# Performance work log

Measured on AMD Instinct MI355X. Metric: run time of the kernel, lower is better.

The kernel has to match this reference:

```python
"""Hybrid bidirectional encoder trunk: DEPTH post-norm (DeepNorm) layers run on two request groups with shared weights.

Per layer: half-step SwiGLU FFN -> parallel token mixers [windowed GQA with sink | dilated mixture attention | memory cross-attention]
merged by per-channel sigmoid gates + one output projection -> half-step SwiGLU FFN. Each sublayer: x <- LN(alpha*x + f(x)).
Inputs: x_prompt (BATCH, SEQ, D_MODEL), x_sample (DEC_BATCH, DEC_SEQ, D_MODEL), mem_prompt (BATCH, 256, D_MODEL),
mem_sample (DEC_BATCH, 256, D_MODEL), per-layer weights stacked on a leading DEPTH axis.
Outputs: (y_prompt (BATCH, SEQ, D_MODEL), y_sample (DEC_BATCH, DEC_SEQ, D_MODEL)).
"""
import jax, jax.numpy as jnp
from jax import lax
import numpy as np

D_MODEL = 1024
BATCH = 16
SEQ = 2048
DEPTH = 2
DEC_BATCH = 4
DEC_SEQ = 8192

HEAD_DIM = 64
A_HEADS = 8
A_KV_HEADS = 2
A_GROUP = A_HEADS // A_KV_HEADS
A_RADIUS = 128
B_HEADS = 8
B_CONFIGS = ((128, 1), (512, 4), (2048, 16))
M_HEADS = 4
M_HEAD_DIM = 128
N_MEM = 256
N_BRANCH = 3
BRANCH_WIDTH = 512
D_FF = 2816
LN_EPS = 1e-5
ALPHA = (2 * DEPTH) ** 0.25
BETA = (8 * DEPTH) ** -0.25
NEG_INF = -1e30

QA_COLS = A_HEADS * HEAD_DIM
KVA_COLS = 2 * A_KV_HEADS * HEAD_DIM
QKVB_COLS = 3 * B_HEADS * HEAD_DIM
QM_COLS = M_HEADS * M_HEAD_DIM
GATE_COLS = N_BRANCH * D_MODEL
IN_COLS = QA_COLS + KVA_COLS + QKVB_COLS + QM_COLS + GATE_COLS


def _alibi_slopes(n):
    return jnp.asarray(2.0 ** (-8.0 * np.arange(1, n + 1) / n), dtype=jnp.float32)


def _layer_norm(x, g, b):
    xf = x.astype(jnp.float32)
    mu = xf.mean(-1, keepdims=True)
    var = jnp.square(xf - mu).mean(-1, keepdims=True)
    return ((xf - mu) * lax.rsqrt(var + LN_EPS) * g.astype(jnp.float32) + b.astype(jnp.float32)).astype(x.dtype)


def _swiglu(x, w_in, w_out):
    gate, up = jnp.split(x @ w_in, 2, axis=-1)
    return (jax.nn.silu(gate) * up) @ w_out


def _banded_attention(q, k, v, radius, slopes, dist_scale, sink=None):
    """q: (B, L, Hkv, G, dh); k, v: (B, L, Hkv, dh). Query t attends keys s with |t-s| <= radius.
    ALiBi bias -slope * dist_scale * |t-s|; optional per-head sink logit (Hkv, G) in the denominator.
    Returns out (B, L, Hkv, G, dh) float32 and lse = log sum_s exp(score) (B, L, Hkv, G)."""
    bsz, length, n_kv, grp, dh = q.shape
    blk = radius
    nb = -(-length // blk)
    pad = nb * blk - length
    qb = jnp.pad(q, ((0, 0), (0, pad), (0, 0), (0, 0), (0, 0))).reshape(bsz, nb, blk, n_kv, grp, dh)

    def _blocks(t):
        tp = jnp.pad(t, ((0, 0), (blk, pad + blk), (0, 0), (0, 0))).reshape(bsz, nb + 2, blk, n_kv, dh)
        return jnp.concatenate([tp[:, :-2], tp[:, 1:-1], tp[:, 2:]], axis=2)

    kb, vb = _blocks(k), _blocks(v)
    s = jnp.einsum('bnqhgd,bnkhd->bnhgqk', qb, kb, preferred_element_type=jnp.float32) * (dh ** -0.5)
    qi = jnp.arange(blk)[:, None]
    ki = jnp.arange(3 * blk)[None, :]
    rel = ki - blk - qi
    dist = jnp.abs(rel).astype(jnp.float32) * dist_scale
    key_pos = jnp.arange(nb)[:, None, None] * blk - blk + ki[None]
    valid = (jnp.abs(rel)[None] <= radius) & (key_pos >= 0) & (key_pos < length)
    s = s - slopes[:, :, None, None] * dist
    s = jnp.where(valid[None, :, None, None], s, NEG_INF)
    m = s.max(-1)
    if sink is not None:
        m = jnp.maximum(m, sink[:, :, None])
    p = jnp.exp(s - m[..., None])
    denom = p.sum(-1)
    total = denom + jnp.exp(sink[:, :, None] - m) if sink is not None else denom
    o = jnp.einsum('bnhgqk,bnkhd->bnqhgd', p, vb.astype(jnp.float32))
    o = o / total.transpose(0, 1, 4, 2, 3)[..., None]
    o = o.reshape(bsz, nb * blk, n_kv, grp, dh)[:, :length]
    lse = (m + jnp.log(denom)).transpose(0, 1, 4, 2, 3).reshape(bsz, nb * blk, n_kv, grp)[:, :length]
    return o, lse


def _dilated_attention(q, k, v, slopes):
    """LongNet-style mixture of dilations, centred. q, k, v: (B, S, H, dh) -> (B, S, H, dh) float32."""
    bsz, seq, nh, dh = q.shape
    outs, lses = [], []
    for window, dil in B_CONFIGS:
        radius = window // (2 * dil)
        sub_len = seq // dil

        def _sub(t):
            return t.reshape(bsz, sub_len, dil, nh, dh).transpose(0, 2, 1, 3, 4).reshape(bsz * dil, sub_len, nh, dh)

        o, lse = _banded_attention(_sub(q)[:, :, :, None], _sub(k), _sub(v), radius, slopes[:, None], dil)
        outs.append(o.reshape(bsz, dil, sub_len, nh, dh).transpose(0, 2, 1, 3, 4).reshape(bsz, seq, nh, dh))
        lses.append(lse.reshape(bsz, dil, sub_len, nh).transpose(0, 2, 1, 3).reshape(bsz, seq, nh))
    w = jax.nn.softmax(jnp.stack(lses), axis=0)
    return jnp.einsum('cbsh,cbshd->bshd', w, jnp.stack(outs))


def _memory_attention(q, mem, w_mem_kv):
    """q: (B, S, M_HEADS, M_HEAD_DIM); mem: (B, N_MEM, D) -> (B, S, M_HEADS, M_HEAD_DIM) float32."""
    bsz, n_mem, _ = mem.shape
    km, vm = jnp.split(mem @ w_mem_kv, 2, axis=-1)
    km = km.reshape(bsz, n_mem, M_HEADS, M_HEAD_DIM)
    vm = vm.reshape(bsz, n_mem, M_HEADS, M_HEAD_DIM)
    s = jnp.einsum('bshd,bmhd->bhsm', q, km, preferred_element_type=jnp.float32) * (M_HEAD_DIM ** -0.5)
    p = jax.nn.softmax(s, axis=-1)
    return jnp.einsum('bhsm,bmhd->bshd', p, vm.astype(jnp.float32))


def _token_mix(x, mem, w_in, w_mem_kv, sink_a, w_branch, w_out):
    bsz, seq, _ = x.shape
    h = x @ w_in
    q_a, kv_a, qkv_b, q_m, gates = jnp.split(
        h, [QA_COLS, QA_COLS + KVA_COLS, QA_COLS + KVA_COLS + QKVB_COLS, QA_COLS + KVA_COLS + QKVB_COLS + QM_COLS], axis=-1)
    k_a, v_a = jnp.split(kv_a.reshape(bsz, seq, 2, A_KV_HEADS, HEAD_DIM), 2, axis=2)
    o_a, _ = _banded_attention(q_a.reshape(bsz, seq, A_KV_HEADS, A_GROUP, HEAD_DIM), k_a[:, :, 0], v_a[:, :, 0], A_RADIUS,
                               _alibi_slopes(A_HEADS).reshape(A_KV_HEADS, A_GROUP), 1,
                               sink=sink_a.astype(jnp.float32).reshape(A_KV_HEADS, A_GROUP))
    qkv_b = qkv_b.reshape(bsz, seq, 3, B_HEADS, HEAD_DIM)
    o_b = _dilated_attention(qkv_b[:, :, 0], qkv_b[:, :, 1], qkv_b[:, :, 2], _alibi_slopes(B_HEADS))
    o_m = _memory_attention(q_m.reshape(bsz, seq, M_HEADS, M_HEAD_DIM), mem, w_mem_kv)
    branches = jnp.stack([o_a.reshape(bsz, seq, BRANCH_WIDTH), o_b.reshape(bsz, seq, BRANCH_WIDTH),
                          o_m.reshape(bsz, seq, BRANCH_WIDTH)], axis=2).astype(x.dtype)
    proj = jnp.einsum('bsie,ied->bsid', branches, w_branch)
    g = jax.nn.sigmoid(gates).reshape(bsz, seq, N_BRANCH, D_MODEL)
    return (g * proj).sum(axis=2) @ w_out


def setup_inputs(seed: int = 0) -> dict:
    key = jax.random.key(seed)
    ks = jax.random.split(key, 20)
    f32 = jnp.float32

    def nrm(k, shape, scale):
        return jax.random.normal(k, shape, f32) * scale

    return {
        "x_prompt": nrm(ks[0], (BATCH, SEQ, D_MODEL), 1.0),
        "x_sample": nrm(ks[1], (DEC_BATCH, DEC_SEQ, D_MODEL), 1.0),
        "mem_prompt": nrm(ks[2], (BATCH, N_MEM, D_MODEL), 1.0),
        "mem_sample": nrm(ks[3], (DEC_BATCH, N_MEM, D_MODEL), 1.0),
        "ffn1_w_in": nrm(ks[4], (DEPTH, D_MODEL, 2 * D_FF), D_MODEL ** -0.5),
        "ffn1_w_out": nrm(ks[5], (DEPTH, D_FF, D_MODEL), BETA * D_FF ** -0.5),
        "ln1_g": 1.0 + nrm(ks[6], (DEPTH, D_MODEL), 0.02),
        "ln1_b": nrm(ks[7], (DEPTH, D_MODEL), 0.02),
        "w_in": nrm(ks[8], (DEPTH, D_MODEL, IN_COLS), D_MODEL ** -0.5),
        "w_mem_kv": nrm(ks[9], (DEPTH, D_MODEL, 2 * QM_COLS), D_MODEL ** -0.5),
        "sink_a": nrm(ks[10], (DEPTH, A_HEADS), 1.0),
        "w_branch": nrm(ks[11], (DEPTH, N_BRANCH, BRANCH_WIDTH, D_MODEL), BRANCH_WIDTH ** -0.5),
        "w_out": nrm(ks[12], (DEPTH, D_MODEL, D_MODEL), BETA * D_MODEL ** -0.5),
        "ln2_g": 1.0 + nrm(ks[13], (DEPTH, D_MODEL), 0.02),
        "ln2_b": nrm(ks[14], (DEPTH, D_MODEL), 0.02),
        "ffn2_w_in": nrm(ks[15], (DEPTH, D_MODEL, 2 * D_FF), D_MODEL ** -0.5),
        "ffn2_w_out": nrm(ks[16], (DEPTH, D_FF, D_MODEL), BETA * D_FF ** -0.5),
        "ln3_g": 1.0 + nrm(ks[17], (DEPTH, D_MODEL), 0.02),
        "ln3_b": nrm(ks[18], (DEPTH, D_MODEL), 0.02),
    }


def reference(x_prompt, x_sample, mem_prompt, mem_sample, ffn1_w_in, ffn1_w_out, ln1_g, ln1_b, w_in, w_mem_kv,
              sink_a, w_branch, w_out, ln2_g, ln2_b, ffn2_w_in, ffn2_w_out, ln3_g, ln3_b):
    def trunk(x, mem):
        for l in range(DEPTH):
            x = _layer_norm(ALPHA * x + 0.5 * _swiglu(x, ffn1_w_in[l], ffn1_w_out[l]), ln1_g[l], ln1_b[l])
            x = _layer_norm(ALPHA * x + _token_mix(x, mem, w_in[l], w_mem_kv[l], sink_a[l], w_branch[l], w_out[l]),
                            ln2_g[l], ln2_b[l])
            x = _layer_norm(ALPHA * x + 0.5 * _swiglu(x, ffn2_w_in[l], ffn2_w_out[l]), ln3_g[l], ln3_b[l])
        return x

    y_prompt = trunk(x_prompt, mem_prompt)
    y_sample = trunk(x_sample, mem_sample)
    return (y_prompt, y_sample)
```

## Files before the change

### kernel.hip

```cpp
#include <hip/hip_runtime.h>
#include <hip/hip_cooperative_groups.h>
#include <cstdio>
#include <cstdint>
namespace cg = cooperative_groups;

#define LAS __attribute__((address_space(3)))
typedef unsigned short bf16_t;
typedef short bf16x8 __attribute__((ext_vector_type(8)));
typedef short s16x4 __attribute__((ext_vector_type(4)));
typedef float f32x4 __attribute__((ext_vector_type(4)));
typedef float f32x2 __attribute__((ext_vector_type(2)));
typedef unsigned u32x4 __attribute__((ext_vector_type(4)));
typedef unsigned u32x2 __attribute__((ext_vector_type(2)));

constexpr int D = 1024, DFF = 2816, NLAYER = 2;
constexpr int TC = 16384;
constexpr int NCHUNK = 4;
constexpr int INC = 5888, PROJC = 2816, GATEC = 3072, BRC = 1536;
constexpr int NMEM = 256, MEMROWS = 5120;
constexpr float LN_EPS = 1e-5f;
constexpr float ALPHA = 1.41421356237309515f;
constexpr float LOG2E = 1.44269504088896341f;

constexpr size_t MiB = 1u << 20;
// ... 32 lines not shown
__device__ __forceinline__ unsigned cvt_pk_h(float lo, float hi) { const f16x2 v = {(_Float16)lo, (_Float16)hi}; return __builtin_bit_cast(unsigned, v); }
__device__ __forceinline__ float h_lo(unsigned u) { return (float)__builtin_bit_cast(f16x2, u)[0]; }
__device__ __forceinline__ float h_hi(unsigned u) { return (float)__builtin_bit_cast(f16x2, u)[1]; }
__device__ __forceinline__ float fast_exp2(float x) { return __builtin_amdgcn_exp2f(x); }
__device__ __forceinline__ float fast_rcp(float x) { return __builtin_amdgcn_rcpf(x); }
__device__ __forceinline__ float sigmoidf_fast(float v) { return fast_rcp(1.0f + fast_exp2(-LOG2E * v)); }
__device__ __forceinline__ float rowgrp_max(float m) {
    const auto r = __builtin_amdgcn_permlane16_swap(__float_as_uint(m), __float_as_uint(m), false, false);
    const float a = fmaxf(__uint_as_float(r[0]), __uint_as_float(r[1]));
    const auto r2 = __builtin_amdgcn_permlane32_swap(__float_as_uint(a), __float_as_uint(a), false, false);
    return fmaxf(__uint_as_float(r2[0]), __uint_as_float(r2[1]));
}
__device__ __forceinline__ float rowgrp_sum(float m) {
    const auto r = __builtin_amdgcn_permlane16_swap(__float_as_uint(m), __float_as_uint(m), false, false);
    const float a = __uint_as_float(r[0]) + __uint_as_float(r[1]);
    const auto r2 = __builtin_amdgcn_permlane32_swap(__float_as_uint(a), __float_as_uint(a), false, false);
    return __uint_as_float(r2[0]) + __uint_as_float(r2[1]);
}
__device__ __forceinline__ float wave_sum(float v) {
#pragma unroll
    for (int o = 1; o < 64; o <<= 1) v += __shfl_xor(v, o);
    return v;
}

#define XB_TMO      128
#define XB_XCNT(j)  (256  + 64 * (j))
#define XB_XSUB(j)  (1280 + 64 * (j))
#define XB_XGEN(j)  (2304 + 64 * (j))
#define XB_TOP      3328
#define XB_TOPGEN   3392
#define XCD_BAR_WORDS 3456
#define XB_SPIN_CAP (1u << 18)

__device__ __forceinline__ unsigned xb_ld(unsigned* p)              { return __hip_atomic_load(p, __ATOMIC_RELAXED, __HIP_MEMORY_SCOPE_AGENT); }
__device__ __forceinline__ unsigned xb_add(unsigned* p, unsigned v) { return __hip_atomic_fetch_add(p, v, __ATOMIC_RELAXED, __HIP_MEMORY_SCOPE_AGENT); }
__device__ __forceinline__ unsigned xb_xcc_id() { return (unsigned)__builtin_amdgcn_s_getreg((3 << 11) | 20) & 0xFu; }
#define XB_SPIN(cond, bar) do { unsigned _sp = 0; while (cond) { __builtin_amdgcn_s_sleep(1); \
    if ((++_sp & 255u) == 0u) { if (xb_ld(&(bar)[XB_TMO])) break; if (_sp > XB_SPIN_CAP) { atomicAdd(&(bar)[XB_TMO], 1u); break; } } } } while (0)

struct XcdBarrier {
    unsigned* bar; unsigned x;
    volatile LAS unsigned* st;
};

__device__ __forceinline__ XcdBarrier xcd_barrier_post(unsigned* bar, volatile LAS unsigned* st) {
    XcdBarrier b; b.bar = bar; b.x = xb_xcc_id(); b.st = st;
    if (threadIdx.x == 0) (void)xb_add(&bar[XB_XCNT(b.x)], 1u);
    return b;
}
__device__ __forceinline__ void xcd_barrier_complete(unsigned* bar, unsigned x, unsigned& nloc, unsigned& nx) {
    const unsigned G = gridDim.x * gridDim.y * gridDim.z;
    unsigned sum, cnt, mine, sp = 0u;
    for (;;) {
        sum = 0u; cnt = 0u; mine = 0u;
#pragma unroll
        for (unsigned j = 0; j < 16; ++j) { const unsigned c = xb_ld(&bar[XB_XCNT(j)]); sum += c; cnt += (c > 0u) ? 1u : 0u; mine = (j == x) ? c : mine; }
        if (sum == G) break;
        __builtin_amdgcn_s_sleep(1);
        if ((++sp & 255u) == 0u) { if (xb_ld(&bar[XB_TMO])) break; if (sp > XB_SPIN_CAP) { atomicAdd(&bar[XB_TMO], 1u); break; } }
    }
    nloc = mine > 0u ? mine : 1u; nx = cnt > 0u ? cnt : 1u;
}

__device__ __forceinline__ void xcd_barrier(const XcdBarrier& b) {
    asm volatile("s_waitcnt vmcnt(0)" ::: "memory");
    __syncthreads();
    if (threadIdx.x == 0) {
        unsigned* bar = b.bar;
        __builtin_amdgcn_s_waitcnt(0);
        unsigned nloc = b.st[0], nx = b.st[1];
        if (nloc == 0u) { xcd_barrier_complete(bar, b.x, nloc, nx); b.st[0] = nloc; b.st[1] = nx; }
        const unsigned old = xb_add(&bar[XB_XSUB(b.x)], 1u);
        const unsigned gen = old / nloc;
        if (old + 1u == (gen + 1u) * nloc) {
            __builtin_amdgcn_fence(__ATOMIC_RELEASE, "agent");
            asm volatile("s_waitcnt vmcnt(0)" ::: "memory");
            const unsigned og = xb_add(&bar[XB_TOP], 1u);
            const unsigned tg = og / nx;
            if (og + 1u == (tg + 1u) * nx) xb_add(&bar[XB_TOPGEN], 1u);
            else XB_SPIN(xb_ld(&bar[XB_TOPGEN]) == tg, bar);
            __builtin_amdgcn_fence(__ATOMIC_ACQUIRE, "agent");
            xb_add(&bar[XB_XGEN(b.x)], 1u);
            asm volatile("s_waitcnt vmcnt(0)" ::: "memory");
        } else {
            XB_SPIN(xb_ld(&bar[XB_XGEN(b.x)]) == gen, bar);
            __builtin_amdgcn_fence(__ATOMIC_ACQUIRE, "agent");
            asm volatile("s_waitcnt vmcnt(0)" ::: "memory");
        }
    }
    __syncthreads();
}


namespace pg8 {
constexpr int BM = 256, BK = 64, HALF = 128, HTB = HALF * BK * 2, STAGE_BYTES = 8 * HTB, NXCD = 8, WGM = 4;
__host__ __device__ __forceinline__ int lds_byte(int r, int c) { const int st = (r >> 4) * 2 + (c >> 5), rr = r & 15, cc = c & 31, ob = rr * 64 + cc * 2; return st * 1024 + (ob ^ (((ob >> 9) & 1) << 5)); }
__host__ __device__ __forceinline__ void stage_rc(int b, int& R, int& C) { const int st = b / 1024, sb = b % 1024, swz = sb ^ (((sb >> 9) & 1) << 5); R = (st >> 1) * 16 + swz / 64; C = (st & 1) * 32 + (swz % 64) / 2; }
__host__ __device__ __forceinline__ int perm32(int rho) { const int n = rho >> 4, i = rho & 15; return 8 * (i >> 2) + 4 * n + (i & 3); }

struct Unit { int pm, pn, z; };
struct Gemm { const bf16_t* A; const bf16_t* Bt; int M, N, K, lda, ldb; size_t za, zb; };

struct Order {
    int nM, nN, nZ, nwg, G, c;
    __device__ void init(int M, int N, int nZ_, int G_, int c_) { nM = M / BM; nN = N / BM; nZ = nZ_; nwg = nM * nN; G = G_; c = c_; }
    __device__ bool next(int i, Unit& u) const {
        const int ti = i / nZ; u.z = i - ti * nZ;
        const long L = (long)ti * G + c; if (L >= nwg) return false;
        int wgid = (int)L; { const int q = nwg / NXCD, r = nwg % NXCD, xcd = wgid % NXCD, off = wgid / NXCD; wgid = (xcd < r ? xcd * (q + 1) : r * (q + 1) + (xcd - r) * q) + off; }
        const int nig = WGM * nN, gid = wgid / nig, fm = gid * WGM, gsz = (nM - fm) < WGM ? (nM - fm) : WGM;
        u.pm = fm + ((wgid % nig) % gsz); u.pn = (wgid % nig) / gsz; return true;
    }
};

template <class Epi>
__device__ __forceinline__ void gemm_phase(LAS unsigned char* lds, const Gemm g, const Order& S, const Epi& E) {
    int tid = threadIdx.x; asm volatile("" : "+v"(tid));
    const int wid = __builtin_amdgcn_readfirstlane(tid >> 6), lane = tid & 63, wr = wid >> 2, wc = wid & 3, fr = lane & 15, fq = lane >> 4;
    const int K = g.K, nt = K / BK;
    unsigned voffA[2], voffB[2];
#pragma unroll
    for (int i = 0; i < 2; ++i) { int R, C; stage_rc(tid * 16 + i * 8192, R, C); const int Rb = Epi::PERM ? ((R & ~31) + perm32(R & 31)) : R;
        voffA[i] = (unsigned)(R * g.lda + C) * 2u; voffB[i] = (unsigned)(Rb * g.ldb + C) * 2u; }
    const size_t kstep = (size_t)(BK * 2);
    const size_t hstepA = (size_t)HALF * g.lda * 2, hstepB = (size_t)HALF * g.ldb * 2;
    const unsigned ldsw = (unsigned)wid * 1024u;
    const int aoff = lds_byte(wr * 64 + fr, fq * 8), boff = lds_byte(wc * 32 + fr, fq * 8);
#define PG8_SA(b, h) (((b) * 2 + (h)) * HTB)
#define PG8_SB(b, h) ((4 + (b) * 2 + (h)) * HTB)
#define PG8_STAGE(bufoff, gbase, voff) do { _Pragma("unroll") for (int _i = 0; _i < 2; ++_i) \
        __builtin_amdgcn_global_load_lds((const unsigned*)((const char*)(gbase) + (voff)[_i]), (LAS unsigned*)(lds + (bufoff) + ldsw + _i * 8192), 16, 0, 0); } while (0)
#define PG8_LDA(dst, b, h) do { _Pragma("unroll") for (int m = 0; m < 4; ++m) _Pragma("unroll") for (int k = 0; k < 2; ++k) dst[m][k] = *(const LAS bf16x8*)(lds + PG8_SA(b, h) + aoff + m * 2048 + k * 1024); } while (0)
#define PG8_LDB(dst, b, h) do { _Pragma("unroll") for (int n = 0; n < 2; ++n) _Pragma("unroll") for (int k = 0; k < 2; ++k) dst[n][k] = *(const LAS bf16x8*)(lds + PG8_SB(b, h) + boff + n * 2048 + k * 1024); } while (0)
#define PG8_MMA(ai, bj, At, Bt) do { __builtin_amdgcn_s_setprio(1); _Pragma("unroll") for (int m = 0; m < 4; ++m) _Pragma("unroll") for (int n = 0; n < 2; ++n) _Pragma("unroll") for (int k = 0; k < 2; ++k) \
        acc[ai][bj][m][n] = __builtin_amdgcn_mfma_f32_16x16x32_bf16(Bt[n][k], At[m][k], acc[ai][bj][m][n], 0, 0, 0); __builtin_amdgcn_s_setprio(0); } while (0)
#define PG8_WAIT_V(n) asm volatile("s_waitcnt vmcnt(" #n ")" ::: "memory")
#define PG8_WAIT_L(n) asm volatile("s_waitcnt lgkmcnt(" #n ")" ::: "memory")
#define PG8_BAR __builtin_amdgcn_s_barrier()
#define PG8_SCHED __builtin_amdgcn_sched_barrier(0)
    Unit cur, nxt; int ui = 0;
    if (!S.next(0, cur)) return;
    f32x4 acc[2][2][4][2];
#pragma unroll
    for (int a = 0; a < 2; ++a)
#pragma unroll
        for (int b = 0; b < 2; ++b)
#pragma unroll
            for (int m = 0; m < 4; ++m)
#pragma unroll
                for (int n = 0; n < 2; ++n) acc[a][b][m][n] = (f32x4){0.f, 0.f, 0.f, 0.f};
    bf16x8 At[4][2], B0[2][2], B1[2][2];
    const char* cA = (const char*)(g.A + (size_t)cur.pm * BM * g.lda + (size_t)cur.z * g.za);
    const char* cB = (const char*)(g.Bt + (size_t)cur.pn * BM * g.ldb + (size_t)cur.z * g.zb);
    PG8_STAGE(PG8_SB(0, 0), cB, voffB); PG8_STAGE(PG8_SA(0, 0), cA, voffA); PG8_STAGE(PG8_SB(0, 1), cB + hstepB, voffB); PG8_STAGE(PG8_SA(0, 1), cA + hstepA, voffA);
    if (wr == 1) PG8_BAR;
    PG8_WAIT_V(4); PG8_BAR;
    PG8_STAGE(PG8_SB(1, 0), cB + kstep, voffB); PG8_STAGE(PG8_SA(1, 0), cA + kstep, voffA); PG8_STAGE(PG8_SB(1, 1), cB + hstepB + kstep, voffB);
    PG8_WAIT_V(6); PG8_BAR;
    for (;;) {
        const bool has_next = S.next(ui + 1, nxt);
        const char* nA = has_next ? (const char*)(g.A + (size_t)nxt.pm * BM * g.lda + (size_t)nxt.z * g.za) : cA;
        const char* nB = has_next ? (const char*)(g.Bt + (size_t)nxt.pn * BM * g.ldb + (size_t)nxt.z * g.zb) : cB;
        for (int t = 0; t < nt; t += 2) {
            const bool last = (t == nt - 2);
            const char* a1 = cA + (size_t)(t + 1) * kstep;
            const char* a2 = last ? nA : cA + (size_t)(t + 2) * kstep; const char* b2 = last ? nB : cB + (size_t)(t + 2) * kstep;
            const char* a3 = a2 + kstep; const char* b3 = b2 + kstep;
            PG8_LDB(B0, 0, 0); PG8_SCHED; PG8_LDA(At, 0, 0); PG8_STAGE(PG8_SA(1, 1), a1 + hstepA, voffA);
            PG8_WAIT_L(8); PG8_BAR; PG8_WAIT_L(0); PG8_MMA(0, 0, At, B0); PG8_BAR; PG8_SCHED;
            PG8_LDB(B1, 0, 1); PG8_STAGE(PG8_SB(0, 0), b2, voffB);
            PG8_BAR; PG8_WAIT_L(0); PG8_MMA(0, 1, At, B1); PG8_BAR;
            PG8_LDA(At, 0, 1); PG8_STAGE(PG8_SA(0, 0), a2, voffA);
            PG8_BAR; PG8_WAIT_L(0); PG8_MMA(1, 0, At, B0); PG8_BAR; PG8_SCHED;
            PG8_STAGE(PG8_SB(0, 1), b2 + hstepB, voffB);
            PG8_WAIT_V(6); PG8_BAR; PG8_MMA(1, 1, At, B1); PG8_BAR;
            PG8_LDB(B0, 1, 0); PG8_SCHED; PG8_LDA(At, 1, 0); PG8_STAGE(PG8_SA(0, 1), a2 + hstepA, voffA);
            PG8_WAIT_L(8); PG8_BAR; PG8_WAIT_L(0); PG8_MMA(0, 0, At, B0); PG8_BAR; PG8_SCHED;
            PG8_LDB(B1, 1, 1); PG8_STAGE(PG8_SB(1, 0), b3, voffB);
            PG8_BAR; PG8_WAIT_L(0); PG8_MMA(0, 1, At, B1); PG8_BAR;
            PG8_LDA(At, 1, 1); PG8_STAGE(PG8_SA(1, 0), a3, voffA);
            PG8_BAR; PG8_WAIT_L(0); PG8_MMA(1, 0, At, B0); PG8_BAR; PG8_SCHED;
            PG8_STAGE(PG8_SB(1, 1), b3 + hstepB, voffB);
            PG8_WAIT_V(6); PG8_BAR; PG8_MMA(1, 1, At, B1); PG8_BAR;
        }
        if constexpr (!Epi::AFTER_DRAIN) E(acc, cur, wr, wc, fr, fq);
        if (!has_next) break;
        if (!(Epi::KEEP_ACC && nxt.z != 0)) {
#pragma unroll
        for (int a = 0; a < 2; ++a)
#pragma unroll
            for (int b = 0; b < 2; ++b)
#pragma unroll
                for (int m = 0; m < 4; ++m)
#pragma unroll
                    for (int n = 0; n < 2; ++n) acc[a][b][m][n] = (f32x4){0.f, 0.f, 0.f, 0.f};
        }
        cur = nxt; cA = nA; cB = nB; ++ui;
    }
    PG8_WAIT_V(0);
    if (wr == 0) PG8_BAR;
    PG8_BAR;
    if constexpr (Epi::AFTER_DRAIN) E.fused(acc, cur, wr, wc, fr, fq, lds, wid, lane);
#undef PG8_SA
#undef PG8_SB
#undef PG8_STAGE
#undef PG8_LDA
#undef PG8_LDB
#undef PG8_MMA
#undef PG8_WAIT_V
#undef PG8_WAIT_L
#undef PG8_BAR
#undef PG8_SCHED
}

struct EpiSwiglu {
    static constexpr bool PERM = true, AFTER_DRAIN = false, KEEP_ACC = false;
    bf16_t* O; int ldc;
    __device__ __forceinline__ void operator()(const f32x4 (&acc)[2][2][4][2], const Unit& u, int wr, int wc, int fr, int fq) const {
        const int row0 = u.pm * BM + wr * 64 + fr, col0 = u.pn * HALF + wc * 32 + 8 * fq;
#pragma unroll
        for (int ai = 0; ai < 2; ++ai)
#pragma unroll
            for (int m = 0; m < 4; ++m) {
                bf16_t* rowp = O + (size_t)(row0 + ai * HALF + m * 16) * ldc + col0;
                float r[8];
#pragma unroll
                for (int n = 0; n < 2; ++n)
#pragma unroll
                    for (int j = 0; j < 4; ++j) { const float gv = acc[ai][0][m][n][j], uv = acc[ai][1][m][n][j]; r[n * 4 + j] = gv * uv * fast_rcp(1.0f + fast_exp2(-gv)); }
                u32x4 w; w.x = cvt_pk_bf16(r[0], r[1]); w.y = cvt_pk_bf16(r[2], r[3]); w.z = cvt_pk_bf16(r[4], r[5]); w.w = cvt_pk_bf16(r[6], r[7]);
                *(u32x4*)rowp = w;
            }
    }
};
struct EpiResidLN {
    static constexpr bool PERM = true, AFTER_DRAIN = true, KEEP_ACC = false;
    float* xout; bf16_t* X16; bf16_t* XB; const float* gam; const float* bet; float beta;
    unsigned long long* xbuf; unsigned* cnt; unsigned want;
    __device__ __forceinline__ void fused(f32x4 (&acc)[2][2][4][2], const Unit& u, int wr, int wc, int fr, int fq, LAS unsigned char* lds, int wid, int lane) const {
        LAS f32x2* P = (LAS f32x2*)lds;
        LAS f32x2* S = (LAS f32x2*)(lds + 8192);
        const int row0 = u.pm * BM + wr * 64 + fr, col0 = u.pn * BM + wc * 32 + 8 * fq;
        {
            u32x4 hw[2][2];
#pragma unroll
            for (int bj = 0; bj < 2; ++bj) hw[0][bj] = *(const u32x4*)(X16 + (size_t)row0 * D + col0 + bj * HALF);
#pragma unroll
            for (int gi = 0; gi < 8; ++gi) {
                const int ai = gi >> 2, m = gi & 3;
                if (gi + 1 < 8) { const int ai1 = (gi + 1) >> 2, m1 = (gi + 1) & 3;
#pragma unroll
                    for (int bj = 0; bj < 2; ++bj) hw[(gi + 1) & 1][bj] = *(const u32x4*)(X16 + (size_t)(row0 + ai1 * HALF + m1 * 16) * D + col0 + bj * HALF); }
                asm volatile("" ::: "memory");
#pragma unroll
                for (int bj = 0; bj < 2; ++bj) { const u32x4 h = hw[gi & 1][bj];
                    const f32x4 x0 = (f32x4){h_lo(h.x), h_hi(h.x), h_lo(h.y), h_hi(h.y)}, x1 = (f32x4){h_lo(h.z), h_hi(h.z), h_lo(h.w), h_hi(h.w)};
                    acc[ai][bj][m][0] = x0 * ALPHA + acc[ai][bj][m][0] * beta; acc[ai][bj][m][1] = x1 * ALPHA + acc[ai][bj][m][1] * beta; }
                asm volatile("" : "+v"(acc[ai][0][m][0]), "+v"(acc[ai][0][m][1]), "+v"(acc[ai][1][m][0]), "+v"(acc[ai][1][m][1]));
            }
        }
#pragma unroll
        for (int ai = 0; ai < 2; ++ai)
#pragma unroll
            for (int m = 0; m < 4; ++m) {
                float s = 0.f;
#pragma unroll
                for (int bj = 0; bj < 2; ++bj)
#pragma unroll
                    for (int n = 0; n < 2; ++n) { const f32x4 x = acc[ai][bj][m][n]; s += (x[0] + x[1]) + (x[2] + x[3]); }
                s = rowgrp_sum(s);
                const float mw = s * (1.0f / 64.0f); float q = 0.f;
#pragma unroll
                for (int bj = 0; bj < 2; ++bj)
#pragma unroll
                    for (int n = 0; n < 2; ++n) { const f32x4 d = acc[ai][bj][m][n] - mw; q += (d[0] * d[0] + d[1] * d[1]) + (d[2] * d[2] + d[3] * d[3]); }
                q = rowgrp_sum(q);
                if (fq == 0) P[(ai * HALF + wr * 64 + m * 16 + fr) * 4 + wc] = (f32x2){mw, q};
            }
        asm volatile("s_waitcnt lgkmcnt(0)" ::: "memory"); __builtin_amdgcn_s_barrier(); asm volatile("" ::: "memory");
        const int row = wid * 32 + (lane & 31);
        if (lane < 32) {
            const f32x2 a = P[row * 4 + 0], b = P[row * 4 + 1], c = P[row * 4 + 2], d = P[row * 4 + 3];
            const float mt = (a.x + b.x + c.x + d.x) * 0.25f;
            const float da = a.x - mt, db = b.x - mt, dc = c.x - mt, dd = d.x - mt;
            const float m2 = (a.y + b.y) + (c.y + d.y) + 64.0f * ((da * da + db * db) + (dc * dc + dd * dd));
            unsigned long long* slot = xbuf + ((size_t)((u.pm & 63) * BM + row) * 4 + u.pn);
            __hip_atomic_store(slot, ((unsigned long long)__float_as_uint(m2) << 32) | __float_as_uint(mt), __ATOMIC_RELAXED, __HIP_MEMORY_SCOPE_AGENT);
        }
        asm volatile("s_waitcnt vmcnt(0)" ::: "memory");
        if (lane == 0) __hip_atomic_fetch_add(cnt + 64 * (u.pm & 63), 1u, __ATOMIC_RELAXED, __HIP_MEMORY_SCOPE_AGENT);
        if (wid == 0) {
            unsigned spins = 0;
            while ((unsigned)__builtin_amdgcn_readfirstlane(__hip_atomic_load(cnt + 64 * (u.pm & 63), __ATOMIC_RELAXED, __HIP_MEMORY_SCOPE_AGENT)) < want) { __builtin_amdgcn_s_sleep(2); if (++spins > (1u << 22)) break; }
            __builtin_amdgcn_fence(__ATOMIC_ACQUIRE, "agent");
        }
        asm volatile("s_waitcnt vmcnt(0) lgkmcnt(0)" ::: "memory"); __builtin_amdgcn_s_barrier(); asm volatile("" ::: "memory");
        if (lane < 32) {
            const unsigned long long* slot = xbuf + (size_t)((u.pm & 63) * BM + row) * 4; float mt[4], m2[4]; float ms = 0.f;
#pragma unroll
            for (int t = 0; t < 4; ++t) { const unsigned long long w = __hip_atomic_load(slot + t, __ATOMIC_RELAXED, __HIP_MEMORY_SCOPE_AGENT); mt[t] = __uint_as_float((unsigned)w); m2[t] = __uint_as_float((unsigned)(w >> 32)); ms += mt[t]; }
            const float mean = ms * 0.25f; float q = 0.f;
#pragma unroll
            for (int t = 0; t < 4; ++t) { const float dm = mt[t] - mean; q += m2[t] + 256.0f * dm * dm; }
            S[row] = (f32x2){mean, 1.0f / sqrtf(q * (1.0f / 1024.0f) + LN_EPS)};
        }
        asm volatile("s_waitcnt lgkmcnt(0)" ::: "memory"); __builtin_amdgcn_s_barrier(); asm volatile("" ::: "memory");
        f32x4 gv[2][2], bv[2][2];
#pragma unroll
        for (int bj = 0; bj < 2; ++bj)
#pragma unroll
            for (int n = 0; n < 2; ++n) { gv[bj][n] = *(const f32x4*)(gam + col0 + bj * HALF + 4 * n); bv[bj][n] = *(const f32x4*)(bet + col0 + bj * HALF + 4 * n); }
#pragma unroll
        for (int ai = 0; ai < 2; ++ai)
#pragma unroll
            for (int m = 0; m < 4; ++m) { const int r = ai * HALF + wr * 64 + m * 16 + fr; const f32x2 sr = S[r]; const size_t off = (size_t)(u.pm * BM + r) * D + col0;
#pragma unroll
                for (int bj = 0; bj < 2; ++bj) {
                    const f32x4 y0 = (acc[ai][bj][m][0] - sr.x) * sr.y * gv[bj][0] + bv[bj][0], y1 = (acc[ai][bj][m][1] - sr.x) * sr.y * gv[bj][1] + bv[bj][1];
                    if (xout) { *(f32x4*)(xout + off + bj * HALF) = y0; *(f32x4*)(xout + off + bj * HALF + 4) = y1; }
                    else { u32x4 hw; hw.x = cvt_pk_h(y0[0], y0[1]); hw.y = cvt_pk_h(y0[2], y0[3]); hw.z = cvt_pk_h(y1[0], y1[1]); hw.w = cvt_pk_h(y1[2], y1[3]); *(u32x4*)(X16 + off + bj * HALF) = hw;
                        u32x4 w; w.x = cvt_pk_bf16(y0[0], y0[1]); w.y = cvt_pk_bf16(y0[2], y0[3]); w.z = cvt_pk_bf16(y1[0], y1[1]); w.w = cvt_pk_bf16(y1[2], y1[3]); *(u32x4*)(XB + off + bj * HALF) = w; } }
                asm volatile("" ::: "memory"); }
    }
};
struct EpiInproj {
    static constexpr bool PERM = true, AFTER_DRAIN = false, KEEP_ACC = false;
    bf16_t* P; bf16_t* G;
    __device__ __forceinline__ void operator()(const f32x4 (&acc)[2][2][4][2], const Unit& u, int wr, int wc, int fr, int fq) const {
        const bool isg = u.pn >= 11;
        bf16_t* base = isg ? G : P; const int ldc = isg ? GATEC : PROJC; const int colt = isg ? (u.pn - 11) * BM : u.pn * BM;
        const int row0 = u.pm * BM + wr * 64 + fr, col0 = colt + wc * 32 + 8 * fq;
#pragma unroll
        for (int ai = 0; ai < 2; ++ai)
#pragma unroll
            for (int m = 0; m < 4; ++m) { bf16_t* rowp = base + (size_t)(row0 + ai * HALF + m * 16) * ldc + col0;
#pragma unroll
                for (int bj = 0; bj < 2; ++bj) { f32x4 v0 = acc[ai][bj][m][0], v1 = acc[ai][bj][m][1];
                    if (isg) {
#pragma unroll
                        for (int j = 0; j < 4; ++j) { v0[j] = fmaxf(sigmoidf_fast(v0[j]), 1e-30f); v1[j] = fmaxf(sigmoidf_fast(v1[j]), 1e-30f); } }
                    u32x4 w; w.x = cvt_pk_bf16(v0[0], v0[1]); w.y = cvt_pk_bf16(v0[2], v0[3]); w.z = cvt_pk_bf16(v1[0], v1[1]); w.w = cvt_pk_bf16(v1[2], v1[3]);
                    *(u32x4*)(rowp + bj * HALF) = w; } }
    }
};
struct EpiBf16Plain {
    static constexpr bool PERM = true, AFTER_DRAIN = false, KEEP_ACC = false;
    bf16_t* O; int ldc;
    __device__ __forceinline__ void operator()(const f32x4 (&acc)[2][2][4][2], const Unit& u, int wr, int wc, int fr, int fq) const {
        const int row0 = u.pm * BM + wr * 64 + fr, col0 = u.pn * BM + wc * 32 + 8 * fq;
#pragma unroll
        for (int ai = 0; ai < 2; ++ai)
#pragma unroll
            for (int m = 0; m < 4; ++m) { bf16_t* rowp = O + (size_t)(row0 + ai * HALF + m * 16) * ldc + col0;
#pragma unroll
                for (int bj = 0; bj < 2; ++bj) { const f32x4 v0 = acc[ai][bj][m][0], v1 = acc[ai][bj][m][1];
                    u32x4 w; w.x = cvt_pk_bf16(v0[0], v0[1]); w.y = cvt_pk_bf16(v0[2], v0[3]); w.z = cvt_pk_bf16(v1[0], v1[1]); w.w = cvt_pk_bf16(v1[2], v1[3]);
                    *(u32x4*)(rowp + bj * HALF) = w; } }
    }
};
struct EpiBranch {
    static constexpr bool PERM = true, AFTER_DRAIN = false, KEEP_ACC = true;
    const bf16_t* G; bf16_t* O;
    __device__ __forceinline__ void operator()(f32x4 (&acc)[2][2][4][2], const Unit& u, int wr, int wc, int fr, int fq) const {
        const int row0 = u.pm * BM + wr * 64 + fr, col0 = u.pn * BM + wc * 32 + 8 * fq;
        const bool mid = u.z < 2;
        const bf16_t* g0p = G + (size_t)u.z * D + col0; const bf16_t* g1p = G + (size_t)(mid ? u.z + 1 : u.z) * D + col0;
        u32x4 gq[2][2][2];
#pragma unroll
        for (int bj = 0; bj < 2; ++bj) { gq[0][bj][0] = *(const u32x4*)(g0p + (size_t)row0 * GATEC + bj * HALF); gq[0][bj][1] = *(const u32x4*)(g1p + (size_t)row0 * GATEC + bj * HALF); }
#pragma unroll
        for (int gi = 0; gi < 8; ++gi) {
            const int ai = gi >> 2, m = gi & 3; const size_t row = (size_t)(row0 + ai * HALF + m * 16);
            if (gi + 1 < 8) { const size_t row1 = (size_t)(row0 + ((gi + 1) >> 2) * HALF + ((gi + 1) & 3) * 16);
#pragma unroll
                for (int bj = 0; bj < 2; ++bj) { gq[(gi + 1) & 1][bj][0] = *(const u32x4*)(g0p + row1 * GATEC + bj * HALF); gq[(gi + 1) & 1][bj][1] = *(const u32x4*)(g1p + row1 * GATEC + bj * HALF); } }
            asm volatile("" ::: "memory");
#pragma unroll
            for (int bj = 0; bj < 2; ++bj) {
                const int col = col0 + bj * HALF;
                const u32x4 gw = gq[gi & 1][bj][0];
                f32x4 g0 = (f32x4){bf_lo(gw.x), bf_hi(gw.x), bf_lo(gw.y), bf_hi(gw.y)}, g1 = (f32x4){bf_lo(gw.z), bf_hi(gw.z), bf_lo(gw.w), bf_hi(gw.w)};
                if (mid) {
                    const u32x4 nw = gq[gi & 1][bj][1];
#pragma unroll
                    for (int j = 0; j < 2; ++j) { const unsigned a = j == 0 ? nw.x : nw.y, b = j == 0 ? nw.z : nw.w;
                        g0[2 * j] *= fast_rcp(bf_lo(a)); g0[2 * j + 1] *= fast_rcp(bf_hi(a)); g1[2 * j] *= fast_rcp(bf_lo(b)); g1[2 * j + 1] *= fast_rcp(bf_hi(b)); }
                    acc[ai][bj][m][0] *= g0; acc[ai][bj][m][1] *= g1;
                } else {
                    const f32x4 v0 = g0 * acc[ai][bj][m][0], v1 = g1 * acc[ai][bj][m][1];
                    u32x4 w; w.x = cvt_pk_bf16(v0[0], v0[1]); w.y = cvt_pk_bf16(v0[2], v0[3]); w.z = cvt_pk_bf16(v1[0], v1[1]); w.w = cvt_pk_bf16(v1[2], v1[3]);
                    *(u32x4*)(O + row * D + col) = w; }
            }
            asm volatile("" : "+v"(acc[ai][0][m][0]), "+v"(acc[ai][0][m][1]), "+v"(acc[ai][1][m][0]), "+v"(acc[ai][1][m][1]));
        }
    }
};
}

__device__ __forceinline__ void tr_item(const float* W, int ldw, bf16_t* WT, int ldt, int k0, int n0, int c0, float scale, LAS float* scr, int lane) {
    float wv[32];
#pragma unroll
    for (int i = 0; i < 32; ++i) wv[i] = W[(size_t)(k0 + 2 * i + (lane >> 5)) * ldw + c0 + (lane & 31)];
#pragma unroll
    for (int i = 0; i < 32; ++i) scr[(2 * i + (lane >> 5)) * 33 + (lane & 31)] = wv[i];
    asm volatile("s_waitcnt lgkmcnt(0)" ::: "memory");
    const int c = lane & 7;
#pragma unroll
    for (int j = 0; j < 4; ++j) { const int n = (lane >> 3) + 8 * j; const LAS float* sp = scr + (8 * c) * 33 + n;
        u32x4 o; o.x = cvt_pk_bf16(sp[0 * 33] * scale, sp[1 * 33] * scale); o.y = cvt_pk_bf16(sp[2 * 33] * scale, sp[3 * 33] * scale);
        o.z = cvt_pk_bf16(sp[4 * 33] * scale, sp[5 * 33] * scale); o.w = cvt_pk_bf16(sp[6 * 33] * scale, sp[7 * 33] * scale);
        *(u32x4*)(WT + (size_t)(n0 + n) * ldt + k0 + 8 * c) = o; }
    asm volatile("s_waitcnt lgkmcnt(0)" ::: "memory");
}
template <int MODE>
__device__ __forceinline__ void tr_matrix(const float* W, int K, int N, int ldw, bf16_t* WT, int ldt, LAS float* scr, int gw, int ngw, int lane) {
    const int nblk = N / 32, nitems = (K / 64) * nblk;
    for (int it = gw; it < nitems; it += ngw) {
        const int kb = it / nblk, nb = it - kb * nblk, n0 = nb * 32; int c0 = n0; float scale = 1.f;
        if (MODE == 1) { const int tile = n0 >> 8, bj = (n0 >> 7) & 1, c = n0 & 127; c0 = bj * DFF + tile * 128 + c; scale = bj ? 0.6931471805599453f : LOG2E; }
        if (MODE == 2) { if (n0 < 512 || (n0 >= 768 && n0 < 1280)) scale = 0.125f * LOG2E; else if (n0 >= 2304 && n0 < 2816) scale = 0.08838834764831845f * LOG2E; }
        tr_item(W, ldw, WT, ldt, kb * 64, n0, c0, scale, scr, lane);
    }
}

struct AttnP {
    const bf16_t *q, *k, *v; bf16_t* o; float* lse;
    int q_rs, q_toff, kv_rs, o_rs, o_toff, lse_rs, lse_toff;
    int qpos0, qpos_tstep, k_lo, nsteps, sub_len, radius;
    float slope2, slope_tmul;
    float sink2[4];
};
__device__ __forceinline__ s16x4 vtr(const LAS unsigned char* p) {
    typedef short v4i16_t __attribute__((ext_vector_type(4)));
    return __builtin_bit_cast(s16x4, __builtin_amdgcn_ds_read_tr16_b64_v4i16((LAS v4i16_t*)p));
}
template <int DH, int NT, int MODE>
__device__ __forceinline__ void attn_item(const AttnP& P, LAS unsigned char* vl, int lane_in, const LAS unsigned char* kl = nullptr) {
    int lane = lane_in; asm volatile("" : "+v"(lane));
    constexpr bool MASK = MODE < 2, SINK = MODE == 0, LSE = MODE == 1, INLDS = MODE == 3;
    constexpr int NSTEPS = MODE == 0 ? 9 : (MODE == 1 ? 6 : 8), QTSTEP = MODE == 1 ? 16 : 0;
    constexpr float RADF = MODE == 0 ? 128.f : 64.f, SLOPE_TMUL = MODE == 0 ? 0.5f : 1.0f;
    constexpr int KS = DH / 32, ND = DH / 16, VP = DH * 2 + 32, NVL = DH / 16;
    const int fr = lane & 15, g = lane >> 4;
    bf16x8 qf[NT][KS];
#pragma unroll
    for (int i = 0; i < NT; ++i)
#pragma unroll
        for (int ks = 0; ks < KS; ++ks) qf[i][ks] = *(const bf16x8*)(P.q + (size_t)i * P.q_toff + (size_t)fr * P.q_rs + ks * 32 + g * 8);
    f32x4 o[NT][ND]; float mrun[NT], lrun[NT];
#pragma unroll
    for (int i = 0; i < NT; ++i) {
#pragma unroll
        for (int d = 0; d < ND; ++d) o[i][d] = (f32x4){0.f, 0.f, 0.f, 0.f};
        mrun[i] = SINK ? P.sink2[i] : -1e30f; lrun[i] = (SINK && g == 0) ? 1.f : 0.f; }
    bf16x8 kf[2][KS]; u32x4 vr[NVL];
    constexpr int CPR = DH / 8;
    const int kmax = P.sub_len - 1, klo = P.k_lo, kvrs = P.kv_rs;
    const bf16_t* kbase = P.k + g * 8; const bf16_t* vbase = P.v;
    if (!INLDS) {
#pragma unroll
        for (int a = 0; a < 2; ++a) { int kp = klo + 16 * a + fr; kp = kp < 0 ? 0 : (kp > kmax ? kmax : kp);
#pragma unroll
            for (int ks = 0; ks < KS; ++ks) kf[a][ks] = *(const bf16x8*)(kbase + (size_t)kp * kvrs + ks * 32); }
#pragma unroll
        for (int it = 0; it < NVL; ++it) { const int idx = it * 64 + lane, r = idx / CPR, ch = idx % CPR; int kp = klo + r; kp = kp < 0 ? 0 : (kp > kmax ? kmax : kp);
            vr[it] = *(const u32x4*)(vbase + (size_t)kp * kvrs + ch * 8); }
    }
    const LAS unsigned char* vrd = vl + (4 * g + (fr >> 2)) * VP + 8 * (fr & 3);
    const float qbase = (float)(4 * g - P.qpos0 - fr);
    for (int s = 0; s < NSTEPS; ++s) {
        const int k0 = klo + 32 * s;
        asm volatile("" ::: "memory");
        bf16x8 kc[2][KS];
        if (INLDS) {
#pragma unroll
            for (int a = 0; a < 2; ++a)
#pragma unroll
                for (int ks = 0; ks < KS; ++ks) kc[a][ks] = *(const LAS bf16x8*)(kl + (32 * s + 16 * a + fr) * VP + (ks * 32 + 8 * g) * 2);
        } else {
#pragma unroll
        for (int it = 0; it < NVL; ++it) { const int idx = it * 64 + lane, r = idx / CPR, ch = idx % CPR; *(LAS u32x4*)(vl + r * VP + ch * 16) = vr[it]; }
#pragma unroll
        for (int a = 0; a < 2; ++a)
#pragma unroll
            for (int ks = 0; ks < KS; ++ks) kc[a][ks] = kf[a][ks];
        }
        if (!INLDS && s + 1 < NSTEPS) {
            const int k1 = k0 + 32;
#pragma unroll
            for (int a = 0; a < 2; ++a) { int kp = k1 + 16 * a + fr; kp = kp < 0 ? 0 : (kp > kmax ? kmax : kp);
#pragma unroll
                for (int ks = 0; ks < KS; ++ks) kf[a][ks] = *(const bf16x8*)(kbase + (size_t)kp * kvrs + ks * 32); }
#pragma unroll
            for (int it = 0; it < NVL; ++it) { const int idx = it * 64 + lane, r = idx / CPR, ch = idx % CPR; int kp = k1 + r; kp = kp < 0 ? 0 : (kp > kmax ? kmax : kp);
                vr[it] = *(const u32x4*)(vbase + (size_t)kp * kvrs + ch * 8); }
        }
        asm volatile("s_waitcnt lgkmcnt(0)" ::: "memory");
        const bool edge = (k0 < 0) || (k0 + 31 > kmax);
        const float kf0 = (float)k0 + qbase;
        float koff[2][4];
#pragma unroll
        for (int a = 0; a < 2; ++a)
#pragma unroll
            for (int r = 0; r < 4; ++r) { koff[a][r] = (float)(16 * a + r); if (MASK && edge) { const int kp = k0 + 16 * a + 4 * g + r; if (kp < 0 || kp > kmax) koff[a][r] = INFINITY; } }
        bf16x8 pf[NT]; float alv[NT]; bool act[NT];
#pragma unroll
        for (int i = 0; i < NT; ++i) {
            act[i] = !(MODE == 1) || (s >= (i >> 1) && s <= (i >> 1) + 4);
            if (!act[i]) { alv[i] = 1.0f; continue; }
            f32x4 sc[2];
#pragma unroll
            for (int a = 0; a < 2; ++a) { sc[a] = (f32x4){0.f, 0.f, 0.f, 0.f};
#pragma unroll
                for (int ks = 0; ks < KS; ++ks) sc[a] = __builtin_amdgcn_mfma_f32_16x16x32_bf16(kc[a][ks], qf[i][ks], sc[a], 0, 0, 0); }
// ... 258 lines not shown
```

Baseline: 8.490 ms.

## Restructure GEMM main loop into four merged phases and realign epilogue barriers

The 8-phase ping-pong GEMM main loop is reorganized into 4 phases. Each phase loads both B fragments (or issues two global stages) and then runs two MFMA blocks back to back under a single wait/barrier pair, which halves the barrier count per k-step. A new per-epilogue ALIGN flag moves the wave-group stagger barriers so that the two warp-row groups are brought into phase around the non-drain epilogues rather than only at the final drain. This changes the vmcnt/lgkmcnt wait thresholds and the LDS buffer hazard ordering, so correctness depends on the new wait counts still covering every staged buffer.

```diff
diff --git a/kernel.hip b/kernel.hip
--- a/kernel.hip
+++ b/kernel.hip
@@ -208,9 +208,10 @@
     bf16x8 At[4][2], B0[2][2], B1[2][2];
     const char* cA = (const char*)(g.A + (size_t)cur.pm * BM * g.lda + (size_t)cur.z * g.za);
     const char* cB = (const char*)(g.Bt + (size_t)cur.pn * BM * g.ldb + (size_t)cur.z * g.zb);
-    PG8_STAGE(PG8_SB(0, 0), cB, voffB); PG8_STAGE(PG8_SA(0, 0), cA, voffA); PG8_STAGE(PG8_SB(0, 1), cB + hstepB, voffB); PG8_STAGE(PG8_SA(0, 1), cA + hstepA, voffA);
+    constexpr bool ALIGN_EPI = Epi::ALIGN && !Epi::AFTER_DRAIN;
+    PG8_STAGE(PG8_SB(0, 0), cB, voffB); PG8_STAGE(PG8_SB(0, 1), cB + hstepB, voffB); PG8_STAGE(PG8_SA(0, 0), cA, voffA); PG8_STAGE(PG8_SA(0, 1), cA + hstepA, voffA);
     if (wr == 1) PG8_BAR;
-    PG8_WAIT_V(4); PG8_BAR;
+    PG8_WAIT_V(2); PG8_BAR;
     PG8_STAGE(PG8_SB(1, 0), cB + kstep, voffB); PG8_STAGE(PG8_SA(1, 0), cA + kstep, voffA); PG8_STAGE(PG8_SB(1, 1), cB + hstepB + kstep, voffB);
     PG8_WAIT_V(6); PG8_BAR;
     for (;;) {
@@ -222,23 +223,16 @@
             const char* a1 = cA + (size_t)(t + 1) * kstep;
             const char* a2 = last ? nA : cA + (size_t)(t + 2) * kstep; const char* b2 = last ? nB : cB + (size_t)(t + 2) * kstep;
             const char* a3 = a2 + kstep; const char* b3 = b2 + kstep;
-            PG8_LDB(B0, 0, 0); PG8_SCHED; PG8_LDA(At, 0, 0); PG8_STAGE(PG8_SA(1, 1), a1 + hstepA, voffA);
-            PG8_WAIT_L(8); PG8_BAR; PG8_WAIT_L(0); PG8_MMA(0, 0, At, B0); PG8_BAR; PG8_SCHED;
-            PG8_LDB(B1, 0, 1); PG8_STAGE(PG8_SB(0, 0), b2, voffB);
-            PG8_BAR; PG8_WAIT_L(0); PG8_MMA(0, 1, At, B1); PG8_BAR;
-            PG8_LDA(At, 0, 1); PG8_STAGE(PG8_SA(0, 0), a2, voffA);
-            PG8_BAR; PG8_WAIT_L(0); PG8_MMA(1, 0, At, B0); PG8_BAR; PG8_SCHED;
-            PG8_STAGE(PG8_SB(0, 1), b2 + hstepB, voffB);
-            PG8_WAIT_V(6); PG8_BAR; PG8_MMA(1, 1, At, B1); PG8_BAR;
-            PG8_LDB(B0, 1, 0); PG8_SCHED; PG8_LDA(At, 1, 0); PG8_STAGE(PG8_SA(0, 1), a2 + hstepA, voffA);
-            PG8_WAIT_L(8); PG8_BAR; PG8_WAIT_L(0); PG8_MMA(0, 0, At, B0); PG8_BAR; PG8_SCHED;
-            PG8_LDB(B1, 1, 1); PG8_STAGE(PG8_SB(1, 0), b3, voffB);
-            PG8_BAR; PG8_WAIT_L(0); PG8_MMA(0, 1, At, B1); PG8_BAR;
-            PG8_LDA(At, 1, 1); PG8_STAGE(PG8_SA(1, 0), a3, voffA);
-            PG8_BAR; PG8_WAIT_L(0); PG8_MMA(1, 0, At, B0); PG8_BAR; PG8_SCHED;
-            PG8_STAGE(PG8_SB(1, 1), b3 + hstepB, voffB);
-            PG8_WAIT_V(6); PG8_BAR; PG8_MMA(1, 1, At, B1); PG8_BAR;
-        }
+            PG8_LDB(B0, 0, 0); PG8_LDB(B1, 0, 1); PG8_SCHED; PG8_LDA(At, 0, 0); PG8_STAGE(PG8_SA(1, 1), a1 + hstepA, voffA);
+            PG8_WAIT_V(8); PG8_WAIT_L(0); PG8_BAR; PG8_MMA(0, 0, At, B0); PG8_MMA(0, 1, At, B1); PG8_BAR; PG8_SCHED;
+            PG8_LDA(At, 0, 1); PG8_STAGE(PG8_SB(0, 0), b2, voffB); PG8_STAGE(PG8_SB(0, 1), b2 + hstepB, voffB); PG8_STAGE(PG8_SA(0, 0), a2, voffA);
+            PG8_WAIT_V(8); PG8_WAIT_L(0); PG8_BAR; PG8_MMA(1, 0, At, B0); PG8_MMA(1, 1, At, B1); PG8_BAR; PG8_SCHED;
+            PG8_LDB(B0, 1, 0); PG8_LDB(B1, 1, 1); PG8_SCHED; PG8_LDA(At, 1, 0); PG8_STAGE(PG8_SA(0, 1), a2 + hstepA, voffA);
+            PG8_WAIT_V(8); PG8_WAIT_L(0); PG8_BAR; PG8_MMA(0, 0, At, B0); PG8_MMA(0, 1, At, B1); PG8_BAR; PG8_SCHED;
+            PG8_LDA(At, 1, 1); PG8_STAGE(PG8_SB(1, 0), b3, voffB); PG8_STAGE(PG8_SB(1, 1), b3 + hstepB, voffB); PG8_STAGE(PG8_SA(1, 0), a3, voffA);
+            PG8_WAIT_V(8); PG8_WAIT_L(0); PG8_BAR; PG8_MMA(1, 0, At, B0); PG8_MMA(1, 1, At, B1); PG8_BAR; PG8_SCHED;
+        }
+        if constexpr (ALIGN_EPI) { if (wr == 0) PG8_BAR; }
         if constexpr (!Epi::AFTER_DRAIN) E(acc, cur, wr, wc, fr, fq);
         if (!has_next) break;
         if (!(Epi::KEEP_ACC && nxt.z != 0)) {
@@ -252,9 +246,10 @@
                     for (int n = 0; n < 2; ++n) acc[a][b][m][n] = (f32x4){0.f, 0.f, 0.f, 0.f};
         }
         cur = nxt; cA = nA; cB = nB; ++ui;
+        if constexpr (ALIGN_EPI) { if (wr == 1) PG8_BAR; }
     }
     PG8_WAIT_V(0);
-    if (wr == 0) PG8_BAR;
+    if constexpr (!ALIGN_EPI) { if (wr == 0) PG8_BAR; }
     PG8_BAR;
     if constexpr (Epi::AFTER_DRAIN) E.fused(acc, cur, wr, wc, fr, fq, lds, wid, lane);
 #undef PG8_SA
@@ -270,7 +265,7 @@
 }
 
 struct EpiSwiglu {
-    static constexpr bool PERM = true, AFTER_DRAIN = false, KEEP_ACC = false;
+    static constexpr bool PERM = true, AFTER_DRAIN = false, KEEP_ACC = false, ALIGN = true;
     bf16_t* O; int ldc;
     __device__ __forceinline__ void operator()(const f32x4 (&acc)[2][2][4][2], const Unit& u, int wr, int wc, int fr, int fq) const {
         const int row0 = u.pm * BM + wr * 64 + fr, col0 = u.pn * HALF + wc * 32 + 8 * fq;
@@ -290,7 +285,7 @@
     }
 };
 struct EpiResidLN {
-    static constexpr bool PERM = true, AFTER_DRAIN = true, KEEP_ACC = false;
+    static constexpr bool PERM = true, AFTER_DRAIN = true, KEEP_ACC = false, ALIGN = false;
     float* xout; bf16_t* X16; bf16_t* XB; const float* gam; const float* bet; float beta;
     unsigned long long* xbuf; unsigned* cnt; unsigned want;
     __device__ __forceinline__ void fused(f32x4 (&acc)[2][2][4][2], const Unit& u, int wr, int wc, int fr, int fq, LAS unsigned char* lds, int wid, int lane) const {
@@ -380,7 +375,7 @@
     }
 };
 struct EpiInproj {
-    static constexpr bool PERM = true, AFTER_DRAIN = false, KEEP_ACC = false;
+    static constexpr bool PERM = true, AFTER_DRAIN = false, KEEP_ACC = false, ALIGN = true;
     bf16_t* P; bf16_t* G;
     __device__ __forceinline__ void operator()(const f32x4 (&acc)[2][2][4][2], const Unit& u, int wr, int wc, int fr, int fq) const {
         const bool isg = u.pn >= 11;
@@ -400,7 +395,7 @@
     }
 };
 struct EpiBf16Plain {
-    static constexpr bool PERM = true, AFTER_DRAIN = false, KEEP_ACC = false;
+    static constexpr bool PERM = true, AFTER_DRAIN = false, KEEP_ACC = false, ALIGN = true;
     bf16_t* O; int ldc;
     __device__ __forceinline__ void operator()(const f32x4 (&acc)[2][2][4][2], const Unit& u, int wr, int wc, int fr, int fq) const {
         const int row0 = u.pm * BM + wr * 64 + fr, col0 = u.pn * BM + wc * 32 + 8 * fq;
@@ -415,7 +410,7 @@
     }
 };
 struct EpiBranch {
-    static constexpr bool PERM = true, AFTER_DRAIN = false, KEEP_ACC = true;
+    static constexpr bool PERM = true, AFTER_DRAIN = false, KEEP_ACC = true, ALIGN = true;
     const bf16_t* G; bf16_t* O;
     __device__ __forceinline__ void operator()(f32x4 (&acc)[2][2][4][2], const Unit& u, int wr, int wc, int fr, int fq) const {
         const int row0 = u.pm * BM + wr * 64 + fr, col0 = u.pn * BM + wc * 32 + 8 * fq;
```

New measurement: 8.216 ms. 1.03x faster.
